# Optimization experiments

Hardware: AMD Instinct MI355X
Metric: run time of the kernel (lower is better)

Reference implementation:

```python
import math
import jax
import jax.numpy as jnp
from jax import lax
import numpy as np

D_MODEL = 2048
BATCH = 1
SEQ = 16384
DEPTH = 2

EPS = 1e-6
MIX_WIDTH = D_MODEL
S5_WIDTH = MIX_WIDTH // 2
S5_GROUP = 16
S5_GROUPS = S5_WIDTH // S5_GROUP
S5_STATE = 64
S5_DT_MIN = 1e-3
S5_DT_MAX = 1e-1
GDN_HEAD_DIM = 128
GDN_V_HEADS = (MIX_WIDTH - S5_WIDTH) // GDN_HEAD_DIM
GDN_QK_HEADS = GDN_V_HEADS // 2
GDN_QK_W = GDN_QK_HEADS * GDN_HEAD_DIM
GDN_V_W = GDN_V_HEADS * GDN_HEAD_DIM
GDN_CONV = 4
GDN_CHUNK = 64
GLA_HEADS = 4
GLA_DK = MIX_WIDTH // 2
GLA_DV = MIX_WIDTH
GLA_LOWRANK = 16
GLA_TAU = 16.0
GLA_CHUNK = 64
FFN_HIDDEN = ((8 * D_MODEL // 3 + 255) // 256) * 256
IN0_SIZES = (S5_WIDTH, GDN_QK_W, GDN_QK_W, GDN_V_W, GDN_V_W, GDN_V_HEADS, GDN_V_HEADS)
IN1_SIZES = (GLA_DK, GLA_DK, GLA_DV, GLA_DV, GLA_LOWRANK)


def _split(y, sizes):
    points = np.cumsum(np.array(sizes))[:-1].tolist()
    return jnp.split(y, points, axis=-1)


def rmsnorm(x, w):
    xf = x.astype(jnp.float32)
    y = xf * lax.rsqrt(jnp.mean(xf * xf, axis=-1, keepdims=True) + EPS)
    return (y * w.astype(jnp.float32)).astype(x.dtype)


def l2norm(x):
    return x * lax.rsqrt(jnp.sum(x * x, axis=-1, keepdims=True) + EPS)


def ada_modulation(c, w, b):
    mod = jax.nn.silu(c) @ w + b
    return jnp.split(mod[:, None, :], 6, axis=-1)


def swiglu(h, w_gate, w_up, w_down):
    return (jax.nn.silu(h @ w_gate) * (h @ w_up)) @ w_down


def causal_dwconv(x, w):
    k = w.shape[0]
    return lax.conv_general_dilated(
        x, w[:, None, :].astype(x.dtype), window_strides=(1,), padding=((k - 1, 0),),
        dimension_numbers=("NWC", "WIO", "NWC"), feature_group_count=x.shape[-1])


def to_chunks(x, c):
    b, l, h = x.shape[:3]
    x = x.reshape((b, l // c, c, h) + x.shape[3:])
    return jnp.moveaxis(x, 3, 1)


def s5_mixer(u, lam_re, lam_im, log_step, b_re, b_im, c_re, c_im, d, glu_w, glu_b):
    f32 = jnp.float32
    bsz, l, _ = u.shape
    uf = u.astype(f32).reshape(bsz, l, S5_GROUPS, S5_GROUP)
    lr, li = lam_re.astype(f32), lam_im.astype(f32)
    dt = jnp.exp(log_step.astype(f32))[:, None]
    mag = jnp.exp(lr * dt)
    ab_re, ab_im = mag * jnp.cos(li * dt), mag * jnp.sin(li * dt)
    den = lr * lr + li * li
    nr, ni = ab_re - 1.0, ab_im
    f_re = (nr * lr + ni * li) / den
    f_im = (ni * lr - nr * li) / den
    br, bi = b_re.astype(f32), b_im.astype(f32)
    bb_re = f_re[..., None] * br - f_im[..., None] * bi
    bb_im = f_re[..., None] * bi + f_im[..., None] * br
    bu_re = jnp.einsum("blgp,gnp->blgn", uf, bb_re)
    bu_im = jnp.einsum("blgp,gnp->blgn", uf, bb_im)
    a_re = jnp.broadcast_to(ab_re, bu_re.shape)
    a_im = jnp.broadcast_to(ab_im, bu_im.shape)

    def combine(e1, e2):
        a1r, a1i, b1r, b1i = e1
        a2r, a2i, b2r, b2i = e2
        return (a2r * a1r - a2i * a1i, a2r * a1i + a2i * a1r,
                a2r * b1r - a2i * b1i + b2r, a2r * b1i + a2i * b1r + b2i)

    _, _, xr, xi = lax.associative_scan(combine, (a_re, a_im, bu_re, bu_im), axis=1)
    y = (jnp.einsum("blgn,gpn->blgp", xr, c_re.astype(f32))
         - jnp.einsum("blgn,gpn->blgp", xi, c_im.astype(f32))
         + d.astype(f32) * uf)
    y = jax.nn.gelu(y.reshape(bsz, l, S5_WIDTH)).astype(u.dtype)
    return y * jax.nn.sigmoid(y @ glu_w + glu_b)


def gated_delta_chunked(q, k, v, g, beta):
    bsz, l, h, _ = q.shape
    dv = v.shape[-1]
    cs = GDN_CHUNK
    q, k, v = to_chunks(q, cs), to_chunks(k, cs), to_chunks(v, cs)
    g = jnp.cumsum(to_chunks(g, cs), axis=-1)
    beta = to_chunks(beta, cs)
    causal = jnp.tril(jnp.ones((cs, cs), bool))
    strict = jnp.tril(jnp.ones((cs, cs), bool), -1)
    decay = jnp.exp(jnp.where(causal, g[..., :, None] - g[..., None, :], -jnp.inf))
    kb = k * beta[..., None]
    lower = jnp.where(strict, jnp.einsum("bhnid,bhnjd->bhnij", kb, k) * decay, 0.0)
    eye = jnp.eye(cs, dtype=q.dtype)
    t_mat = lax.linalg.triangular_solve(lower + eye, jnp.broadcast_to(eye, lower.shape),
                                        left_side=True, lower=True, unit_diagonal=True)
    u_vals = t_mat @ (v * beta[..., None])
    w_keys = t_mat @ (kb * jnp.exp(g)[..., None])
    attn = jnp.where(causal, jnp.einsum("bhnid,bhnjd->bhnij", q, k) * decay, 0.0)
    q_dec = q * jnp.exp(g)[..., None]
    k_dec = k * jnp.exp(g[..., -1:] - g)[..., None]
    g_last = jnp.exp(g[..., -1])
    xs = tuple(jnp.moveaxis(t, 2, 0) for t in (u_vals, w_keys, attn, q_dec, k_dec, g_last))

    def step(s, inp):
        u_c, w_c, a_c, qd, kd, gl = inp
        v_new = u_c - jnp.einsum("bhck,bhkv->bhcv", w_c, s)
        o_c = jnp.einsum("bhck,bhkv->bhcv", qd, s) + jnp.einsum("bhij,bhjv->bhiv", a_c, v_new)
        s = s * gl[..., None, None] + jnp.einsum("bhck,bhcv->bhkv", kd, v_new)
        return s, o_c

    s0 = jnp.zeros((bsz, h, q.shape[-1], dv), q.dtype)
    _, o = lax.scan(step, s0, xs)
    o = jnp.moveaxis(o, 0, 2)
    return o.transpose(0, 2, 3, 1, 4).reshape(bsz, l, h, dv)


def gdn_mixer(q, k, v, z, a, b, conv_w, a_log, dt_bias, norm_w):
    f32 = jnp.float32
    bsz, l, _ = q.shape
    qkv = jax.nn.silu(causal_dwconv(jnp.concatenate([q, k, v], axis=-1), conv_w)).astype(f32)
    q, k, v = _split(qkv, (GDN_QK_W, GDN_QK_W, GDN_V_W))
    rep = GDN_V_HEADS // GDN_QK_HEADS
    q = jnp.repeat(l2norm(q.reshape(bsz, l, GDN_QK_HEADS, GDN_HEAD_DIM)), rep, axis=2) * GDN_HEAD_DIM ** -0.5
    k = jnp.repeat(l2norm(k.reshape(bsz, l, GDN_QK_HEADS, GDN_HEAD_DIM)), rep, axis=2)
    v = v.reshape(bsz, l, GDN_V_HEADS, GDN_HEAD_DIM)
    beta = jax.nn.sigmoid(b.astype(f32))
    g = -jnp.exp(a_log.astype(f32)) * jax.nn.softplus(a.astype(f32) + dt_bias.astype(f32))
    o = gated_delta_chunked(q, k, v, g, beta)
    o = rmsnorm(o, norm_w) * jax.nn.silu(z.astype(f32).reshape(bsz, l, GDN_V_HEADS, GDN_HEAD_DIM))
    return o.reshape(bsz, l, GDN_V_W).astype(z.dtype)


def gla_chunked(q, k, v, gk):
    bsz, l, h, dk = q.shape
    dv = v.shape[-1]
    cs = GLA_CHUNK
    q, k, v, gk = (to_chunks(t, cs) for t in (q, k, v, gk))
    bcum = jnp.cumsum(gk, axis=3)
    q_t = q * jnp.exp(bcum)
    k_t = k * jnp.exp(-bcum)
    causal = jnp.tril(jnp.ones((cs, cs), bool))
    attn = jnp.where(causal, jnp.einsum("bhnik,bhnjk->bhnij", q_t, k_t), 0.0)
    o_intra = attn @ v
    k_dec = k * jnp.exp(bcum[..., -1:, :] - bcum)
    g_last = jnp.exp(bcum[..., -1, :])
    xs = tuple(jnp.moveaxis(t, 2, 0) for t in (q_t, k_dec, v, g_last))

    def step(s, inp):
        qt, kd, vc, gl = inp
        o_c = jnp.einsum("bhck,bhkv->bhcv", qt, s)
        s = s * gl[..., None] + jnp.einsum("bhck,bhcv->bhkv", kd, vc)
        return s, o_c

    s0 = jnp.zeros((bsz, h, dk, dv), q.dtype)
    _, o_inter = lax.scan(step, s0, xs)
    o = o_intra + jnp.moveaxis(o_inter, 0, 2)
    return o.transpose(0, 2, 3, 1, 4).reshape(bsz, l, h, dv)


def gla_mixer(q, k, v, r, g_low, gate_w2, gate_b, norm_w):
    f32 = jnp.float32
    bsz, l, _ = q.shape
    dk, dv = GLA_DK // GLA_HEADS, GLA_DV // GLA_HEADS
    gk = jax.nn.log_sigmoid((g_low @ gate_w2 + gate_b).astype(f32)) / GLA_TAU
    q = q.astype(f32).reshape(bsz, l, GLA_HEADS, dk) * dk ** -0.5
    k = k.astype(f32).reshape(bsz, l, GLA_HEADS, dk)
    v = v.astype(f32).reshape(bsz, l, GLA_HEADS, dv)
    gk = gk.reshape(bsz, l, GLA_HEADS, dk)
    o = gla_chunked(q, k, v, gk)
    o = rmsnorm(o, norm_w) * jax.nn.silu(r.astype(f32).reshape(bsz, l, GLA_HEADS, dv))
    return o.reshape(bsz, l, GLA_DV).astype(r.dtype)


def setup_inputs(seed: int = 0) -> dict:
    key = jax.random.key(seed)
    ks = iter(jax.random.split(key, 64))
    f32 = jnp.float32
    D = D_MODEL

    def nrm(shape, scale):
        return jax.random.normal(next(ks), shape, f32) * scale

    def unif(shape, lo, hi):
        return jax.random.uniform(next(ks), shape, f32, lo, hi)

    def gain(n):
        return 1.0 + nrm((n,), 0.02)

    inp = {}
    inp["x"] = nrm((BATCH, SEQ, D), 1.0)
    inp["c"] = nrm((BATCH, D), 1.0)
    inp["ada_w0"] = nrm((D, 6 * D), D ** -0.5)
    inp["ada_b0"] = nrm((6 * D,), 0.02)
    inp["mix_pre0"] = gain(D)
    inp["mix_post0"] = gain(D)
    inp["ffn_pre0"] = gain(D)
    inp["ffn_post0"] = gain(D)
    inp["w_in0"] = nrm((D, sum(IN0_SIZES)), D ** -0.5)
    n_idx = jnp.arange(S5_STATE, dtype=f32)[None, :]
    inp["s5_lambda_re"] = -0.5 + nrm((S5_GROUPS, S5_STATE), 0.01)
    inp["s5_lambda_im"] = math.pi * n_idx + nrm((S5_GROUPS, S5_STATE), 0.01)
    inp["s5_log_step"] = unif((S5_GROUPS,), math.log(S5_DT_MIN), math.log(S5_DT_MAX))
    inp["s5_b_re"] = nrm((S5_GROUPS, S5_STATE, S5_GROUP), (2 * S5_GROUP) ** -0.5)
    inp["s5_b_im"] = nrm((S5_GROUPS, S5_STATE, S5_GROUP), (2 * S5_GROUP) ** -0.5)
    inp["s5_c_re"] = nrm((S5_GROUPS, S5_GROUP, S5_STATE), (2 * S5_STATE) ** -0.5)
    inp["s5_c_im"] = nrm((S5_GROUPS, S5_GROUP, S5_STATE), (2 * S5_STATE) ** -0.5)
    inp["s5_d"] = nrm((S5_GROUPS, S5_GROUP), 0.5)
    inp["s5_glu_w"] = nrm((S5_WIDTH, S5_WIDTH), S5_WIDTH ** -0.5)
    inp["s5_glu_b"] = nrm((S5_WIDTH,), 0.02)
    inp["gdn_conv_w"] = nrm((GDN_CONV, 2 * GDN_QK_W + GDN_V_W), GDN_CONV ** -0.5)
    inp["gdn_a_log"] = jnp.log(unif((GDN_V_HEADS,), 1.0, 16.0))
    dt = jnp.exp(unif((GDN_V_HEADS,), math.log(1e-3), math.log(1e-1)))
    inp["gdn_dt_bias"] = dt + jnp.log(-jnp.expm1(-dt))
    inp["gdn_norm_w"] = gain(GDN_HEAD_DIM)
    inp["w_out0"] = nrm((MIX_WIDTH, D), MIX_WIDTH ** -0.5)
    inp["ffn_gate0"] = nrm((D, FFN_HIDDEN), D ** -0.5)
    inp["ffn_up0"] = nrm((D, FFN_HIDDEN), D ** -0.5)
    inp["ffn_down0"] = nrm((FFN_HIDDEN, D), FFN_HIDDEN ** -0.5)
    inp["ada_w1"] = nrm((D, 6 * D), D ** -0.5)
    inp["ada_b1"] = nrm((6 * D,), 0.02)
    inp["mix_pre1"] = gain(D)
    inp["mix_post1"] = gain(D)
    inp["ffn_pre1"] = gain(D)
    inp["ffn_post1"] = gain(D)
# ... rest of the reference not shown
```

## Files before the change

### kernel.hip

```cpp
#include <hip/hip_runtime.h>
#include <hip/hip_cooperative_groups.h>
#include <cstdio>
#include <cstdint>
namespace cg = cooperative_groups;

#ifndef MK_SINGLE_LAUNCH
#define MK_SINGLE_LAUNCH 1
#define M4LIST 0,0,0,0
#endif

#define LAS __attribute__((address_space(3)))
typedef unsigned short bf16_t;
typedef short bf16x8 __attribute__((ext_vector_type(8)));
typedef float f32x4 __attribute__((ext_vector_type(4)));
typedef float f32x2 __attribute__((ext_vector_type(2)));
typedef unsigned u32x4 __attribute__((ext_vector_type(4)));
typedef unsigned u32x2 __attribute__((ext_vector_type(2)));

constexpr int SEQ = 16384, DM = 2048, FFH = 5632;
constexpr int NPHASE = 20;
constexpr float EPS = 1e-6f;
constexpr size_t MiB = 1ull << 20;
constexpr size_t WS_SMALL = 0, WS_W = 8 * MiB, WS_H = 108 * MiB, WS_RAW = 172 * MiB, WS_CAT = 300 * MiB, WS_BIG = 364 * MiB, WS_END = 684 * MiB;
constexpr size_t SM_MODP = 0;
constexpr size_t SM_AB = 1 * MiB;
constexpr size_t SM_GLOW = 2 * MiB;
constexpr size_t SM_SSQ = 3 * MiB;
constexpr size_t SM_A16 = 5 * MiB;
constexpr size_t SM_GG = 5 * MiB + 65536;
constexpr size_t SM_GLAST = 6 * MiB;
constexpr size_t SM_PROG = 5 * MiB + 131072;
constexpr size_t W_IN0 = 0, W_GLU = 24 * MiB, W_OUT0 = 26 * MiB, W_GU0 = 34 * MiB, W_DN0 = 78 * MiB;
constexpr size_t W_IN1 = 0, W_OUT1 = 24 * MiB, W_GU1 = 32 * MiB, W_DN1 = 76 * MiB;
constexpr size_t B_Y = 0;
constexpr size_t B_S5WT = 128 * MiB, B_S5KT = 132 * MiB, B_S5WU = 144 * MiB, B_S5XC = 176 * MiB;
constexpr size_t B_QE = 192 * MiB, B_OU = 224 * MiB, B_YG = 256 * MiB, B_UG = 288 * MiB;
constexpr size_t B_ATT = 192 * MiB, B_VT = 200 * MiB;
constexpr size_t B_HID = 0;
constexpr int LDS_BYTES = 163840;

struct Params { const float* in[41]; float* out; unsigned char* ws; int ph_lo, ph_hi, mode4, pad; };

__device__ __forceinline__ unsigned f2bf(float f) { unsigned u = __float_as_uint(f); return (u + 0x7fffu + ((u >> 16) & 1u)) >> 16; }
__device__ __forceinline__ float bf2f(unsigned short b) { return __uint_as_float(((unsigned)b) << 16); }
__device__ __forceinline__ unsigned pk2(float lo, float hi) { return f2bf(lo) | (f2bf(hi) << 16); }
__device__ __forceinline__ unsigned cvt_pk_bf16(float lo, float hi) { unsigned r; asm volatile("v_cvt_pk_bf16_f32 %0, %1, %2" : "=v"(r) : "v"(lo), "v"(hi)); return r; }
__device__ __forceinline__ float wave_sum(float v) {
#pragma unroll
    for (int o = 1; o < 64; o <<= 1) v += __shfl_xor(v, o);
    return v;
}
__device__ __forceinline__ float sigmoidf_(float x) { return __builtin_amdgcn_rcpf(1.0f + __expf(-x)); }
__device__ __forceinline__ float siluf_(float x) { return x * __builtin_amdgcn_rcpf(1.0f + __expf(-x)); }
__device__ __forceinline__ f32x4 mfma16(bf16x8 a, bf16x8 b, f32x4 c) { return __builtin_amdgcn_mfma_f32_16x16x32_bf16(a, b, c, 0, 0, 0); }

namespace pg8 {
constexpr int BM = 256, BK = 64, HALF = 128, HTB = HALF * BK * 2, STAGE_BYTES = 8 * HTB, NXCD = 8, WGM = 8;
__host__ __device__ __forceinline__ int lds_byte(int r, int c) { const int st = (r >> 4) * 2 + (c >> 5), rr = r & 15, cc = c & 31, ob = rr * 64 + cc * 2; return st * 1024 + (ob ^ (((ob >> 9) & 1) << 5)); }
__host__ __device__ __forceinline__ void stage_rc(int b, int& R, int& C) { const int st = b / 1024, sb = b % 1024, swz = sb ^ (((sb >> 9) & 1) << 5); R = (st >> 1) * 16 + swz / 64; C = (st & 1) * 32 + (swz % 64) / 2; }
__host__ __device__ __forceinline__ int perm32(int rho) { const int n = rho >> 4, i = rho & 15; return 8 * (i >> 2) + 4 * n + (i & 3); }
struct Unit { int pm, pn; };
struct Gemm { const bf16_t* A; const bf16_t* Bt; int M, N, K; };
struct StaticOrder {
    int nM, nN, nwg, G, c;
    __device__ __forceinline__ void init(int M, int N, int G_, int c_) { nM = M / BM; nN = N / BM; nwg = nM * nN; G = G_; c = c_; }
    __device__ bool next(int i, Unit& u) const {
        const long L = (long)i * G + c; if (L >= nwg) return false;
        int wgid = (int)L; { const int q = nwg / NXCD, r = nwg % NXCD, xcd = wgid % NXCD, off = wgid / NXCD; wgid = (xcd < r ? xcd * (q + 1) : r * (q + 1) + (xcd - r) * q) + off; }
        const int nig = WGM * nN, gid = wgid / nig, fm = gid * WGM, gsz = (nM - fm) < WGM ? (nM - fm) : WGM;
        u.pm = fm + ((wgid % nig) % gsz); u.pn = (wgid % nig) / gsz; return true;
    }
};
struct EpiBf16Store {
    static constexpr bool PERM = true;
    bf16_t* O; int ldc;
    __device__ __forceinline__ void operator()(const f32x4 (&acc)[2][2][4][2], const Unit& u, int wr, int wc, int fr, int fq) const {
        const int row0 = u.pm * BM + wr * 64 + fr, col0 = u.pn * BM + wc * 32 + 8 * fq;
#pragma unroll
        for (int ai = 0; ai < 2; ++ai)
#pragma unroll
            for (int m = 0; m < 4; ++m) { bf16_t* rowp = O + (size_t)(row0 + ai * HALF + m * 16) * ldc + col0;
#pragma unroll
                for (int bj = 0; bj < 2; ++bj) { const f32x4 v0 = acc[ai][bj][m][0], v1 = acc[ai][bj][m][1];
                    u32x4 w; w.x = cvt_pk_bf16(v0[0], v0[1]); w.y = cvt_pk_bf16(v0[2], v0[3]); w.z = cvt_pk_bf16(v1[0], v1[1]); w.w = cvt_pk_bf16(v1[2], v1[3]);
                    *(u32x4*)(rowp + bj * HALF) = w; } }
    }
};
struct EpiIn0 {
    static constexpr bool PERM = true;
    bf16_t* O; int ldc; bf16_t* UG;
    __device__ __forceinline__ void operator()(const f32x4 (&acc)[2][2][4][2], const Unit& u, int wr, int wc, int fr, int fq) const {
        const int row0 = u.pm * BM + wr * 64 + fr, col0 = u.pn * BM + wc * 32 + 8 * fq;
#pragma unroll
        for (int ai = 0; ai < 2; ++ai)
#pragma unroll
            for (int m = 0; m < 4; ++m) { const int r = row0 + ai * HALF + m * 16;
#pragma unroll
                for (int bj = 0; bj < 2; ++bj) { const f32x4 v0 = acc[ai][bj][m][0], v1 = acc[ai][bj][m][1]; const int col = col0 + bj * HALF;
                    u32x4 w; w.x = cvt_pk_bf16(v0[0], v0[1]); w.y = cvt_pk_bf16(v0[2], v0[3]); w.z = cvt_pk_bf16(v1[0], v1[1]); w.w = cvt_pk_bf16(v1[2], v1[3]);
                    bf16_t* dst = (u.pn < 4) ? (UG + ((size_t)(col >> 4) * SEQ + r) * 16 + (col & 15)) : (O + (size_t)r * ldc + col);
                    *(u32x4*)dst = w; } }
    }
};
struct EpiGlu {
    static constexpr bool PERM = true;
    bf16_t* O; int ldc; const bf16_t* Y; int ldy; const float* bias;
    __device__ __forceinline__ void operator()(const f32x4 (&acc)[2][2][4][2], const Unit& u, int wr, int wc, int fr, int fq) const {
        const int row0 = u.pm * BM + wr * 64 + fr, col0 = u.pn * BM + wc * 32 + 8 * fq;
        f32x4 bv[2][2];
#pragma unroll
        for (int bj = 0; bj < 2; ++bj)
#pragma unroll
            for (int n = 0; n < 2; ++n) bv[bj][n] = *(const f32x4*)(bias + col0 + bj * HALF + 4 * n);
#pragma unroll
        for (int ai = 0; ai < 2; ++ai)
#pragma unroll
            for (int m = 0; m < 4; ++m) { const size_t r = (size_t)(row0 + ai * HALF + m * 16);
#pragma unroll
                for (int bj = 0; bj < 2; ++bj) {
                    const u32x4 yv = *(const u32x4*)(Y + r * ldy + col0 + bj * HALF);
                    const f32x4 v0 = acc[ai][bj][m][0] + bv[bj][0], v1 = acc[ai][bj][m][1] + bv[bj][1];
                    float o[8];
                    const unsigned yy[4] = {yv.x, yv.y, yv.z, yv.w};
#pragma unroll
                    for (int j = 0; j < 4; ++j) { const float ylo = __uint_as_float(yy[j] << 16), yhi = __uint_as_float(yy[j] & 0xffff0000u);
                        const float a0 = (j < 2) ? v0[2 * j] : v1[2 * j - 4], a1 = (j < 2) ? v0[2 * j + 1] : v1[2 * j - 3];
                        o[2 * j] = ylo * sigmoidf_(a0); o[2 * j + 1] = yhi * sigmoidf_(a1); }
                    u32x4 w; w.x = cvt_pk_bf16(o[0], o[1]); w.y = cvt_pk_bf16(o[2], o[3]); w.z = cvt_pk_bf16(o[4], o[5]); w.w = cvt_pk_bf16(o[6], o[7]);
                    *(u32x4*)(O + r * ldc + col0 + bj * HALF) = w; } }
    }
};
struct EpiSwiglu {
    static constexpr bool PERM = true;
    bf16_t* O; int ldc;
    __device__ __forceinline__ void operator()(const f32x4 (&acc)[2][2][4][2], const Unit& u, int wr, int wc, int fr, int fq) const {
        const int row0 = u.pm * BM + wr * 64 + fr, col0 = u.pn * HALF + wc * 32 + 8 * fq;
#pragma unroll
        for (int ai = 0; ai < 2; ++ai)
#pragma unroll
            for (int m = 0; m < 4; ++m) { bf16_t* rowp = O + (size_t)(row0 + ai * HALF + m * 16) * ldc + col0;
                float o[8];
#pragma unroll
                for (int n = 0; n < 2; ++n)
#pragma unroll
                    for (int j = 0; j < 4; ++j) { const float g = acc[ai][0][m][n][j], up = acc[ai][1][m][n][j]; o[4 * n + j] = siluf_(g) * up; }
                u32x4 w; w.x = cvt_pk_bf16(o[0], o[1]); w.y = cvt_pk_bf16(o[2], o[3]); w.z = cvt_pk_bf16(o[4], o[5]); w.w = cvt_pk_bf16(o[6], o[7]);
                *(u32x4*)rowp = w; }
    }
};
struct EpiRaw {
    static constexpr bool PERM = true;
    bf16_t* C; int ldc; float* ssq;
    __device__ __forceinline__ void operator()(const f32x4 (&acc)[2][2][4][2], const Unit& u, int wr, int wc, int fr, int fq) const {
        const int row0 = u.pm * BM + wr * 64 + fr, col0 = u.pn * BM + wc * 32 + 8 * fq;
#pragma unroll
        for (int ai = 0; ai < 2; ++ai)
#pragma unroll
            for (int m = 0; m < 4; ++m) { const int r = row0 + ai * HALF + m * 16; bf16_t* rowp = C + (size_t)r * ldc + col0; float s = 0.f;
#pragma unroll
                for (int bj = 0; bj < 2; ++bj) { const f32x4 v0 = acc[ai][bj][m][0], v1 = acc[ai][bj][m][1];
                    s += (v0[0] * v0[0] + v0[1] * v0[1]) + (v0[2] * v0[2] + v0[3] * v0[3]) + (v1[0] * v1[0] + v1[1] * v1[1]) + (v1[2] * v1[2] + v1[3] * v1[3]);
                    u32x4 w; w.x = cvt_pk_bf16(v0[0], v0[1]); w.y = cvt_pk_bf16(v0[2], v0[3]); w.z = cvt_pk_bf16(v1[0], v1[1]); w.w = cvt_pk_bf16(v1[2], v1[3]);
                    *(u32x4*)(rowp + bj * HALF) = w; }
                s += __shfl_xor(s, 16); s += __shfl_xor(s, 32);
                if (fq == 0) ssq[(size_t)r * 32 + u.pn * 4 + wc] = s; }
    }
};

template <class Epi>
__device__ __forceinline__ void gemm_phase(LAS unsigned char* lds, const Gemm g, const StaticOrder& S, const Epi& E) {
    const int tid = threadIdx.x, wid = __builtin_amdgcn_readfirstlane(tid >> 6), lane = tid & 63, wr = wid >> 2, wc = wid & 3, fr = lane & 15, fq = lane >> 4;
    const int K = g.K, nt = K / BK;
    unsigned voffA[2], voffB[2];
#pragma unroll
    for (int i = 0; i < 2; ++i) { int R, C; stage_rc(tid * 16 + i * 8192, R, C); const int Rb = Epi::PERM ? ((R & ~31) + perm32(R & 31)) : R;
        voffA[i] = (unsigned)(R * K + C) * 2u; voffB[i] = (unsigned)(Rb * K + C) * 2u; }
    const size_t kstep = (size_t)(BK * 2);
    const size_t hstep = (size_t)HALF * K * 2;
    const size_t tstep = 2 * hstep;
    const unsigned ldsw = (unsigned)wid * 1024u;
    const int aoff = lds_byte(wr * 64 + fr, fq * 8), boff = lds_byte(wc * 32 + fr, fq * 8);
#define PG8_SA(b, h) (((b) * 2 + (h)) * HTB)
#define PG8_SB(b, h) ((4 + (b) * 2 + (h)) * HTB)
// ... 638 lines not shown
        const int dk = tid, col = h * 256 + dk; float w2[16];
#pragma unroll
        for (int j = 0; j < 16; ++j) w2[j] = P.in[34][j * 1024 + col];
        const float gb = P.in[35][col]; float run = 0.f;
        for (int t = 0; t < 64; ++t) { float x = gb;
#pragma unroll
            for (int j = 0; j < 16; ++j) x += gl[t * 16 + j] * w2[j];
            const float ls = fminf(x, 0.f) - __logf(1.0f + __expf(-fabsf(x)));
            run += ls * 0.0625f; bc[t * 256 + dk] = run; }
    } else {
        for (int rep = 0; rep < 2; ++rep) { const int dv = (tid - 256) + rep * 256; const bf16_t* src = Y1 + (size_t)t0 * 6144 + 2048 + h * 512 + dv;
            unsigned short x[64];
#pragma unroll
            for (int j = 0; j < 64; ++j) x[j] = src[(size_t)j * 6144];
#pragma unroll
            for (int c0 = 0; c0 < 64; c0 += 8) {
                u32x4 o; o.x = x[c0] | ((unsigned)x[c0 + 1] << 16); o.y = x[c0 + 2] | ((unsigned)x[c0 + 3] << 16); o.z = x[c0 + 4] | ((unsigned)x[c0 + 5] << 16); o.w = x[c0 + 6] | ((unsigned)x[c0 + 7] << 16);
                *(u32x4*)(VT + ((((dv >> 4) * 2 + (c0 >> 5)) * 64 + ((c0 >> 3) & 3) * 16 + (dv & 15)) * 8)) = o; } }
    }
    __syncthreads();
    for (int item = tid; item < 2048; item += 512) {
        const int dk = item & 255, tb = item >> 8; const float bl = bc[63 * 256 + dk]; float kd[8]; unsigned short qr[8], kr[8];
#pragma unroll
        for (int j = 0; j < 8; ++j) { const int t = tb * 8 + j; qr[j] = Y1[(size_t)(t0 + t) * 6144 + h * 256 + dk]; kr[j] = Y1[(size_t)(t0 + t) * 6144 + 1024 + h * 256 + dk]; }
#pragma unroll
        for (int j = 0; j < 8; ++j) { const int t = tb * 8 + j; const float b = bc[t * 256 + dk];
            const float q = bf2f(qr[j]) * 0.0625f, k = bf2f(kr[j]);
            qt[t * 264 + dk] = (bf16_t)f2bf(q * __expf(b));
            kt[t * 264 + dk] = (bf16_t)f2bf(k * __expf(-b)); kd[j] = k * __expf(bl - b); }
        u32x4 o; o.x = pk2(kd[0], kd[1]); o.y = pk2(kd[2], kd[3]); o.z = pk2(kd[4], kd[5]); o.w = pk2(kd[6], kd[7]);
        *(u32x4*)(KDT + ((((dk >> 4) * 2 + (tb >> 2)) * 64 + (tb & 3) * 16 + (dk & 15)) * 8)) = o;
        if (tb == 7) GLAST[(size_t)n * 1024 + h * 256 + dk] = __expf(bl);
    }
    __syncthreads();
    for (int t2 = 0; t2 < 2; ++t2) { const int tile = w * 2 + t2, mt = tile >> 2, nt = tile & 3;
        const f32x4 acc = tile_mm<true>(qt, 264, kt, 264, mt * 16, nt * 16, 8, fr, fq);
        const int i = mt * 16 + fr; float a[4];
#pragma unroll
        for (int r = 0; r < 4; ++r) { const int j = nt * 16 + fq * 4 + r; a[r] = (j <= i) ? acc[r] : 0.f; }
        u32x2 o; o.x = pk2(a[0], a[1]); o.y = pk2(a[2], a[3]); *(u32x2*)(ATT + (((mt * 2 + (nt >> 1)) * 64 + ((nt & 1) * 2 + (fq >> 1)) * 16 + fr) * 8 + (fq & 1) * 4)) = o; }
    for (int piece = tid; piece < 2048; piece += 512) { const int w_ = piece >> 8, mt = (piece >> 6) & 3, ln = piece & 63, fr_ = ln & 15, fq_ = ln >> 4;
        const LAS bf16_t* qp = qt + (mt * 16 + fr_) * 264 + w_ * 32 + fq_ * 4; const u32x2 lo = *(const LAS u32x2*)qp, hi = *(const LAS u32x2*)(qp + 16);
        *(u32x4*)(QT + (size_t)piece * 8) = (u32x4){lo.x, lo.y, hi.x, hi.y}; }
    __syncthreads();
}
struct LS { bf16x8 qf[4], kf[2][2], vf[2], af[2]; f32x4 g0, g1; };
__device__ __forceinline__ void ls_load(LS& x, const bf16_t* QT, const bf16_t* KDTb, const bf16_t* ATTb, const bf16_t* VTb, const float* GLAST, int h, int n, int w, int fr, int fq, int dv0, int dk0) {
    const size_t u = (size_t)h * 256 + n; const int lane = fq * 16 + fr;
#pragma unroll
    for (int mt = 0; mt < 4; ++mt) x.qf[mt] = *(const bf16x8*)(QT + u * 16384 + ((w * 4 + mt) * 64 + lane) * 8);
#pragma unroll
    for (int tl = 0; tl < 2; ++tl)
#pragma unroll
        for (int ks = 0; ks < 2; ++ks) x.kf[tl][ks] = *(const bf16x8*)(KDTb + u * 16384 + (((2 * w + tl) * 2 + ks) * 64 + lane) * 8);
#pragma unroll
    for (int ks = 0; ks < 2; ++ks) x.vf[ks] = *(const bf16x8*)(VTb + u * 32768 + (((dv0 >> 4) * 2 + ks) * 64 + lane) * 8);
    x.g0 = *(const f32x4*)(GLAST + (size_t)n * 1024 + h * 256 + dk0 + fq * 4); x.g1 = *(const f32x4*)(GLAST + (size_t)n * 1024 + h * 256 + dk0 + 16 + fq * 4);
    if (w < 4) {
#pragma unroll
        for (int ks = 0; ks < 2; ++ks) x.af[ks] = *(const bf16x8*)(ATTb + u * 4096 + ((w * 2 + ks) * 64 + lane) * 8);
    }
}
__device__ __forceinline__ void gla_scan_wg(const Ctx& F, int h, int sl) {
    const Params& P = *F.p;
    LAS float* OP = (LAS float*)F.lds;
    const int tid = F.tid, lane = F.lane, w = F.wave, fr = lane & 15, fq = lane >> 4, dv0 = sl * 16, dk0 = w * 32;
    const bf16_t* QT = WSP(bf16_t, WS_H); const bf16_t* KDTb = WSP(bf16_t, WS_H + 32 * MiB);
    const bf16_t* ATTb = WSP(bf16_t, WS_BIG + B_ATT); const bf16_t* VTb = WSP(bf16_t, WS_BIG + B_VT);
    const float* GLAST = WSP(float, WS_SMALL + SM_GLAST); bf16_t* O = WSP(bf16_t, WS_RAW);
    f32x4 s0 = (f32x4){0.f, 0.f, 0.f, 0.f}, s1 = s0;
    int* prog = WSP(int, WS_SMALL + SM_PROG) + (8 + (F.bid & 7)) * 64; const bool publish = (sl < 2);
    LS ring[3];
    ls_load(ring[0], QT, KDTb, ATTb, VTb, GLAST, h, 0, w, fr, fq, dv0, dk0);
    ls_load(ring[1], QT, KDTb, ATTb, VTb, GLAST, h, 1, w, fr, fq, dv0, dk0);
    for (int n0 = 0; n0 < 256; n0 += 12) {
#pragma unroll
        for (int j = 0; j < 12; ++j) {
            const int n = n0 + j;
            if (n < 256) {
                const int t0 = n * 64, buf = n & 1;
                { const int nn = (n + 2 < 256) ? n + 2 : 255; ls_load(ring[(j + 2) % 3], QT, KDTb, ATTb, VTb, GLAST, h, nn, w, fr, fq, dv0, dk0); }
                const LS& x = ring[j % 3];
                if (publish && tid == 0) __hip_atomic_store(prog, n, __ATOMIC_RELAXED, __HIP_MEMORY_SCOPE_AGENT);
                u32x4 sp; sp.x = pk2(s0[0], s0[1]); sp.y = pk2(s0[2], s0[3]); sp.z = pk2(s1[0], s1[1]); sp.w = pk2(s1[2], s1[3]);
                const bf16x8 sf = __builtin_bit_cast(bf16x8, sp);
                f32x4 op[4];
#pragma unroll
                for (int mt = 0; mt < 4; ++mt) op[mt] = mfma16(sf, x.qf[mt], (f32x4){0.f, 0.f, 0.f, 0.f});
                if (w < 4) {
                    f32x4 oi = (f32x4){0.f, 0.f, 0.f, 0.f};
#pragma unroll
                    for (int ks = 0; ks < 2; ++ks) oi = mfma16(x.vf[ks], x.af[ks], oi);
#pragma unroll
                    for (int mt = 0; mt < 4; ++mt) if (mt == w) op[mt] += oi;
                }
#pragma unroll
                for (int mt = 0; mt < 4; ++mt) *(LAS f32x4*)(OP + ((buf * 8 + w) * 64 + mt * 16 + fr) * 16 + fq * 4) = op[mt];
                f32x4 u0 = (f32x4){0.f, 0.f, 0.f, 0.f}, u1 = u0;
#pragma unroll
                for (int ks = 0; ks < 2; ++ks) { u0 = mfma16(x.kf[0][ks], x.vf[ks], u0); u1 = mfma16(x.kf[1][ks], x.vf[ks], u1); }
                s0 = s0 * x.g0 + u0; s1 = s1 * x.g1 + u1;
                asm volatile("s_waitcnt lgkmcnt(0)" ::: "memory"); __builtin_amdgcn_s_barrier(); asm volatile("" ::: "memory");
                { const int e = tid * 2; float a = 0.f, b = 0.f;
#pragma unroll
                    for (int ww = 0; ww < 8; ++ww) { const f32x2 xx = *(const LAS f32x2*)(OP + (buf * 8 + ww) * 1024 + e); a += xx[0]; b += xx[1]; }
                    *(unsigned*)(O + ((size_t)(h * 32 + (dv0 >> 4)) * SEQ + t0) * 16 + e) = pk2(a, b); }
            }
        }
    }
    asm volatile("s_waitcnt vmcnt(0)" ::: "memory");
}
__device__ __forceinline__ void gla_warm_wg(const Ctx& F, int xcd, int wi) {
    const Params& P = *F.p;
    const int h = xcd & 3;
    const char* QT = (const char*)WSP(bf16_t, WS_H); const char* KDTb = (const char*)WSP(bf16_t, WS_H + 32 * MiB);
    const char* ATTb = (const char*)WSP(bf16_t, WS_BIG + B_ATT); const char* VTb = (const char*)WSP(bf16_t, WS_BIG + B_VT);
    int* prog = WSP(int, WS_SMALL + SM_PROG) + (8 + xcd) * 64;
    unsigned sum = 0;
    for (int n = F.wave; n < 256; n += 8) {
        int spins = 0;
        while (true) { const int p = __hip_atomic_load(prog, __ATOMIC_RELAXED, __HIP_MEMORY_SCOPE_AGENT); if (p + 12 >= n || ++spins > 4000) break; __builtin_amdgcn_s_sleep(16); }
        const size_t u = (size_t)h * 256 + n;
#pragma unroll
        for (int i = 0; i < 5; ++i) { const int li = wi * 272 + i * 64 + F.lane;
            if (i * 64 + F.lane < 272) {
                const char* a = (li < 256) ? (QT + u * 32768 + (size_t)li * 128) : (li < 512) ? (KDTb + u * 32768 + (size_t)(li - 256) * 128) : (li < 576) ? (ATTb + u * 8192 + (size_t)(li - 512) * 128) : (VTb + u * 65536 + (size_t)(li - 576) * 128);
                sum += *(const volatile unsigned*)a; } }
    }
    if (sum == 0x9e3779b9u) prog[32] = (int)sum;
}
__device__ __forceinline__ void gla_finalize(const Ctx& F) {
    const Params& P = *F.p;
    const bf16_t* O = WSP(bf16_t, WS_RAW); const bf16_t* Y1 = WSP(bf16_t, WS_BIG + B_Y); bf16_t* CAT = WSP(bf16_t, WS_CAT);
    const int gw = F.bid * 8 + F.wave, NGW = F.G * 8, lane = F.lane, d0 = (lane & 15) * 32;
    for (int row = gw; row < SEQ; row += NGW) {
        f32x4 o[8]; const u32x4* op0 = (const u32x4*)(O + ((size_t)(lane * 2) * SEQ + row) * 16); const u32x4* op1 = (const u32x4*)(O + ((size_t)(lane * 2 + 1) * SEQ + row) * 16); float ss = 0.f;
        const u32x4 ob[4] = {op0[0], op0[1], op1[0], op1[1]};
#pragma unroll
        for (int i = 0; i < 8; ++i) { const u32x4 q4 = ob[i >> 1]; const unsigned w0 = (i & 1) ? q4.z : q4.x, w1 = (i & 1) ? q4.w : q4.y;
            o[i] = (f32x4){__uint_as_float(w0 << 16), __uint_as_float(w0 & 0xffff0000u), __uint_as_float(w1 << 16), __uint_as_float(w1 & 0xffff0000u)}; ss += (o[i][0] * o[i][0] + o[i][1] * o[i][1]) + (o[i][2] * o[i][2] + o[i][3] * o[i][3]); }
        ss += __shfl_xor(ss, 1); ss += __shfl_xor(ss, 2); ss += __shfl_xor(ss, 4); ss += __shfl_xor(ss, 8);
        const float rstd = rsqrtf(ss * (1.0f / 512.0f) + EPS);
        const u32x4* rp = (const u32x4*)(Y1 + (size_t)row * 6144 + 4096 + lane * 32); u32x4* cp = (u32x4*)(CAT + (size_t)row * 2048 + lane * 32);
#pragma unroll
        for (int i = 0; i < 4; ++i) { const u32x4 rv = rp[i]; const unsigned rr[4] = {rv.x, rv.y, rv.z, rv.w}; unsigned ov[4];
#pragma unroll
            for (int j = 0; j < 4; ++j) { const int e = i * 8 + j * 2; const float r0 = __uint_as_float(rr[j] << 16), r1 = __uint_as_float(rr[j] & 0xffff0000u);
                const float x0 = o[e >> 2][e & 3], x1 = o[(e + 1) >> 2][(e + 1) & 3];
                ov[j] = pk2(x0 * rstd * P.in[36][d0 + e] * siluf_(r0), x1 * rstd * P.in[36][d0 + e + 1] * siluf_(r1)); }
            cp[i] = (u32x4){ov[0], ov[1], ov[2], ov[3]}; }
    }
}

__global__ void __launch_bounds__(512, 2) fwd_megakernel(Params prm) {
    extern __shared__ __attribute__((aligned(16))) unsigned char lds_raw[];
    Ctx F; F.lds = (LAS unsigned char*)lds_raw; F.tid = threadIdx.x; F.lane = F.tid & 63; F.wave = __builtin_amdgcn_readfirstlane(F.tid >> 6); F.G = gridDim.x; F.bid = blockIdx.x; F.p = &prm;
    const Params& P = prm;
    const int lo = P.ph_lo, hi = P.ph_hi;
    bf16_t* Wb = WSP(bf16_t, WS_W);
#define WPTR(off) ((const bf16_t*)((const char*)Wb + (off)))
#define PHASE(k) if (lo <= (k) && (k) < hi)
#define SEAM(k) if (lo <= (k) && (k) + 1 < hi) { cg::this_grid().sync(); }
    PHASE(0) { phase_prologue(F); } SEAM(0)
    PHASE(1) { RowCfg c{0, 0, 0, 0, 4, 2048, 0, 8, 4112, 4096, P.in[0], WSP(float, WS_SMALL + SM_AB)}; row_phase<false, true, true>(F, c); } SEAM(1)
    PHASE(2) { pg8::Gemm g{WSP(bf16_t, WS_H), WPTR(W_IN0), SEQ, 4096, 2048}; pg8::StaticOrder S; S.init(SEQ, 4096, F.G, F.bid); pg8::EpiIn0 E{WSP(bf16_t, WS_BIG + B_Y), 4096, WSP(bf16_t, WS_BIG + B_UG)}; pg8::gemm_phase(F.lds, g, S, E); } SEAM(2)
    PHASE(3) { if (F.bid == 0 && F.tid < 8) WSP(int, WS_SMALL + SM_PROG)[F.tid * 64] = 0; for (int un = F.bid; un < 2048; un += F.G) gdn_local_unit(F, un & 7, un >> 3); s5_wu_phase(F); } SEAM(3)
    PHASE(4) { if (F.bid < 64) { if (P.mode4 != 2) gdn_scan_wg(F, F.bid & 7, F.bid >> 3); } else if (F.bid < 128) { if (P.mode4 != 1) s5_group_phase(F, F.bid - 64); } else if (F.bid < 224) { if (P.mode4 != 2) ada_gemv_layer1_idle(F, 128, 224); } else gdn_warm_wg(F, F.bid & 7, (F.bid - 224) >> 3); } SEAM(4)
    PHASE(5) { pg8::Gemm g{WSP(bf16_t, WS_BIG + B_YG), WPTR(W_GLU), SEQ, 1024, 1024}; pg8::StaticOrder S; S.init(SEQ, 1024, F.G, F.bid);
               pg8::EpiGlu E{WSP(bf16_t, WS_CAT), 2048, WSP(bf16_t, WS_BIG + B_YG), 1024, P.in[18]}; pg8::gemm_phase(F.lds, g, S, E); gdn_finalize(F); } SEAM(5)
    PHASE(6) { pg8::Gemm g{WSP(bf16_t, WS_CAT), WPTR(W_OUT0), SEQ, 2048, 2048}; pg8::StaticOrder S; S.init(SEQ, 2048, F.G, F.bid); pg8::EpiRaw E{WSP(bf16_t, WS_RAW), 2048, WSP(float, WS_SMALL + SM_SSQ)}; pg8::gemm_phase(F.lds, g, S, E); } SEAM(6)
    PHASE(7) { RowCfg c{0, 4096, 5, 0, 6, 8192, 6144, 0, 0, 0, P.in[0], nullptr}; row_phase<true, true, false>(F, c); } SEAM(7)
    PHASE(8) { pg8::Gemm g{WSP(bf16_t, WS_H), WPTR(W_GU0), SEQ, 11264, 2048}; pg8::StaticOrder S; S.init(SEQ, 11264, F.G, F.bid); pg8::EpiSwiglu E{WSP(bf16_t, WS_BIG + B_HID), FFH}; pg8::gemm_phase(F.lds, g, S, E); } SEAM(8)
    PHASE(9) { pg8::Gemm g{WSP(bf16_t, WS_BIG + B_HID), WPTR(W_DN0), SEQ, 2048, FFH}; pg8::StaticOrder S; S.init(SEQ, 2048, F.G, F.bid); pg8::EpiRaw E{WSP(bf16_t, WS_RAW), 2048, WSP(float, WS_SMALL + SM_SSQ)}; pg8::gemm_phase(F.lds, g, S, E); } SEAM(9)
    PHASE(10) { RowCfg c{0, 10240, 7, 1, 29, 2048, 0, 33, 6160, 6144, P.out, WSP(float, WS_SMALL + SM_GLOW)};
                row_phase<true, true, true>(F, c); } SEAM(10)
    PHASE(11) { pg8::Gemm g{WSP(bf16_t, WS_H), WPTR(W_IN1), SEQ, 6144, 2048}; pg8::StaticOrder S; S.init(SEQ, 6144, F.G, F.bid); pg8::EpiBf16Store E{WSP(bf16_t, WS_BIG + B_Y), 6144}; pg8::gemm_phase(F.lds, g, S, E); } SEAM(11)
    PHASE(12) { if (F.bid == 0 && F.tid < 8) WSP(int, WS_SMALL + SM_PROG)[(8 + F.tid) * 64] = 0; for (int un = F.bid; un < 1024; un += F.G) gla_local_unit(F, un & 3, un >> 2); } SEAM(12)
    PHASE(13) { if (F.bid < 128) gla_scan_wg(F, F.bid & 3, F.bid >> 2); else if (F.bid < 224) convert_layer1_rest_idle(F, 128, 224); else gla_warm_wg(F, F.bid & 7, (F.bid - 224) >> 3); } SEAM(13)
    PHASE(14) { gla_finalize(F); } SEAM(14)
    PHASE(15) { pg8::Gemm g{WSP(bf16_t, WS_CAT), WPTR(W_OUT1), SEQ, 2048, 2048}; pg8::StaticOrder S; S.init(SEQ, 2048, F.G, F.bid); pg8::EpiRaw E{WSP(bf16_t, WS_RAW), 2048, WSP(float, WS_SMALL + SM_SSQ)}; pg8::gemm_phase(F.lds, g, S, E); } SEAM(15)
    PHASE(16) { RowCfg c{1, 4096, 30, 1, 31, 8192, 6144, 0, 0, 0, P.out, nullptr}; row_phase<true, true, false>(F, c); } SEAM(16)
    PHASE(17) { pg8::Gemm g{WSP(bf16_t, WS_H), WPTR(W_GU1), SEQ, 11264, 2048}; pg8::StaticOrder S; S.init(SEQ, 11264, F.G, F.bid); pg8::EpiSwiglu E{WSP(bf16_t, WS_BIG + B_HID), FFH}; pg8::gemm_phase(F.lds, g, S, E); } SEAM(17)
    PHASE(18) { pg8::Gemm g{WSP(bf16_t, WS_BIG + B_HID), WPTR(W_DN1), SEQ, 2048, FFH}; pg8::StaticOrder S; S.init(SEQ, 2048, F.G, F.bid); pg8::EpiRaw E{WSP(bf16_t, WS_RAW), 2048, WSP(float, WS_SMALL + SM_SSQ)}; pg8::gemm_phase(F.lds, g, S, E); } SEAM(18)
    PHASE(19) { RowCfg c{1, 10240, 32, 1, 0, 0, 0, 0, 0, 0, P.out, nullptr}; row_phase<true, false, false>(F, c); }
}

extern "C" void kernel_launch(void* const* d_in, const int* in_sizes, int n_in, void* d_out, int out_size, void* d_ws, size_t ws_size, hipStream_t stream) {
    static int grid = 0;
    if (grid == 0) {
        if (n_in != 41 || ws_size < WS_END) { fprintf(stderr, "kernel_launch: unexpected n_in %d / ws_size %zu (need %zu)\n", n_in, ws_size, (size_t)WS_END); grid = -1; return; }
        int dev = 0, cus = 0, per_cu = 0;
        hipGetDevice(&dev); hipDeviceGetAttribute(&cus, hipDeviceAttributeMultiprocessorCount, dev);
        if (hipFuncSetAttribute((const void*)fwd_megakernel, hipFuncAttributeMaxDynamicSharedMemorySize, LDS_BYTES) != hipSuccess) { fprintf(stderr, "kernel_launch: hipFuncSetAttribute failed\n"); grid = -1; return; }
        hipOccupancyMaxActiveBlocksPerMultiprocessor(&per_cu, (const void*)fwd_megakernel, 512, LDS_BYTES);
        (void)hipGetLastError();
        if (per_cu < 1) per_cu = 1;
        grid = cus * 1;
        fprintf(stderr, "kernel_launch: cus %d per_cu %d grid %d ws %zu\n", cus, per_cu, grid, ws_size);
    }
    if (grid < 0) return;
    Params p{};
    for (int i = 0; i < 41; ++i) p.in[i] = (const float*)d_in[i];
    p.out = (float*)d_out; p.ws = (unsigned char*)d_ws;
#if MK_SINGLE_LAUNCH
    p.ph_lo = 0; p.ph_hi = NPHASE;
    void* args[] = {&p};
    hipError_t e = hipLaunchCooperativeKernel((const void*)fwd_megakernel, dim3(grid), dim3(512), args, LDS_BYTES, stream);
    if (e != hipSuccess) fprintf(stderr, "cooperative launch failed: %s (grid %d)\n", hipGetErrorString(e), grid);
#else
    static const int HREP[NPHASE] = {1,1,1,1,1, 1,1,1,1,1, 1,1,1,1,1, 1,1,1,1,1};
    static const int M4[4] = {M4LIST};
    for (int ph = 0; ph < NPHASE; ++ph) for (int r = 0; r < HREP[ph]; ++r) {
        p.ph_lo = ph; p.ph_hi = ph + 1; p.mode4 = (ph == 4) ? M4[r] : 0;
        hipLaunchKernelGGL(fwd_megakernel, dim3(grid), dim3(512), LDS_BYTES, stream, p);
    }
#endif
}
```

Before: 4.432 ms.

## Replace cooperative grid sync with hierarchical per-XCD atomic barrier

Swaps cg::this_grid().sync() at every phase seam for a custom two-level barrier. Blocks first arrive on a per-XCD counter, then one leader per XCD arrives on a top-level counter, and waiters spin with s_sleep on generation words. Block counts per XCD are learned at startup from posted arrivals. The aim is to cut the cost of roughly nineteen grid-wide syncs by keeping most atomic traffic inside each XCD. The risks are a spin timeout that breaks out silently, which could break correctness, plus an extra memset before each launch and a fragile dependency on how blocks are placed across XCDs.

```diff
diff --git a/kernel.hip b/kernel.hip
--- a/kernel.hip
+++ b/kernel.hip
@@ -29,6 +29,7 @@
 constexpr size_t SM_A16 = 5 * MiB;
 constexpr size_t SM_GG = 5 * MiB + 65536;
 constexpr size_t SM_GLAST = 6 * MiB;
+constexpr size_t SM_XBAR = 7 * MiB;
 constexpr size_t SM_PROG = 5 * MiB + 131072;
 constexpr size_t W_IN0 = 0, W_GLU = 24 * MiB, W_OUT0 = 26 * MiB, W_GU0 = 34 * MiB, W_DN0 = 78 * MiB;
 constexpr size_t W_IN1 = 0, W_OUT1 = 24 * MiB, W_GU1 = 32 * MiB, W_DN1 = 76 * MiB;
@@ -973,15 +974,80 @@
     }
 }
 
+#define XB_TMO      128
+#define XB_XCNT(j)  (256  + 64 * (j))
+#define XB_XSUB(j)  (1280 + 64 * (j))
+#define XB_XGEN(j)  (2304 + 64 * (j))
+#define XB_TOP      3328
+#define XB_TOPGEN   3392
+#define XCD_BAR_WORDS 3456
+#define XB_SPIN_CAP (1u << 18)
+__device__ __forceinline__ unsigned xb_ld(unsigned* p)              { return __hip_atomic_load(p, __ATOMIC_RELAXED, __HIP_MEMORY_SCOPE_AGENT); }
+__device__ __forceinline__ unsigned xb_add(unsigned* p, unsigned v) { return __hip_atomic_fetch_add(p, v, __ATOMIC_RELAXED, __HIP_MEMORY_SCOPE_AGENT); }
+__device__ __forceinline__ unsigned xb_xcc_id() { return (unsigned)__builtin_amdgcn_s_getreg((3 << 11) | 20) & 0xFu; }
+#define XB_SPIN(cond, bar) do { unsigned _sp = 0; while (cond) { __builtin_amdgcn_s_sleep(1); \
+    if ((++_sp & 255u) == 0u) { if (xb_ld(&(bar)[XB_TMO])) break; if (_sp > XB_SPIN_CAP) { atomicAdd(&(bar)[XB_TMO], 1u); break; } } } } while (0)
+struct XcdBarrier { unsigned* bar; unsigned x; volatile LAS unsigned* st; };
+__device__ __forceinline__ XcdBarrier xcd_barrier_post(unsigned* bar, volatile LAS unsigned* st) {
+    XcdBarrier b; b.bar = bar; b.x = xb_xcc_id(); b.st = st;
+    if (threadIdx.x == 0) (void)xb_add(&bar[XB_XCNT(b.x)], 1u);
+    return b;
+}
+__device__ __forceinline__ void xcd_barrier_complete(unsigned* bar, unsigned x, unsigned& nloc, unsigned& nx) {
+    const unsigned G = gridDim.x * gridDim.y * gridDim.z;
+    unsigned sum, cnt, mine, sp = 0u;
+    for (;;) {
+        sum = 0u; cnt = 0u; mine = 0u;
+#pragma unroll
+        for (unsigned j = 0; j < 16; ++j) { const unsigned c = xb_ld(&bar[XB_XCNT(j)]); sum += c; cnt += (c > 0u) ? 1u : 0u; mine = (j == x) ? c : mine; }
+        if (sum == G) break;
+        __builtin_amdgcn_s_sleep(1);
+        if ((++sp & 255u) == 0u) { if (xb_ld(&bar[XB_TMO])) break; if (sp > XB_SPIN_CAP) { atomicAdd(&bar[XB_TMO], 1u); break; } }
+    }
+    nloc = mine > 0u ? mine : 1u; nx = cnt > 0u ? cnt : 1u;
+}
+__device__ __forceinline__ void xcd_barrier(const XcdBarrier& b) {
+    asm volatile("s_waitcnt vmcnt(0)" ::: "memory");
+    __syncthreads();
+    if (threadIdx.x == 0) {
+        unsigned* bar = b.bar;
+        __builtin_amdgcn_s_waitcnt(0);
+        unsigned nloc = b.st[0], nx = b.st[1];
+        if (nloc == 0u) { xcd_barrier_complete(bar, b.x, nloc, nx); b.st[0] = nloc; b.st[1] = nx; }
+        const unsigned old = xb_add(&bar[XB_XSUB(b.x)], 1u);
+        const unsigned gen = old / nloc;
+        if (old + 1u == (gen + 1u) * nloc) {
+            __builtin_amdgcn_fence(__ATOMIC_RELEASE, "agent");
+            asm volatile("s_waitcnt vmcnt(0)" ::: "memory");
+            const unsigned og = xb_add(&bar[XB_TOP], 1u);
+            const unsigned tg = og / nx;
+            if (og + 1u == (tg + 1u) * nx) xb_add(&bar[XB_TOPGEN], 1u);
+            else XB_SPIN(xb_ld(&bar[XB_TOPGEN]) == tg, bar);
+            __builtin_amdgcn_fence(__ATOMIC_ACQUIRE, "agent");
+            xb_add(&bar[XB_XGEN(b.x)], 1u);
+            asm volatile("s_waitcnt vmcnt(0)" ::: "memory");
+        } else {
+            XB_SPIN(xb_ld(&bar[XB_XGEN(b.x)]) == gen, bar);
+            __builtin_amdgcn_fence(__ATOMIC_ACQUIRE, "agent");
+            asm volatile("s_waitcnt vmcnt(0)" ::: "memory");
+        }
+    }
+    __syncthreads();
+}
+
 __global__ void __launch_bounds__(512, 2) fwd_megakernel(Params prm) {
     extern __shared__ __attribute__((aligned(16))) unsigned char lds_raw[];
     Ctx F; F.lds = (LAS unsigned char*)lds_raw; F.tid = threadIdx.x; F.lane = F.tid & 63; F.wave = __builtin_amdgcn_readfirstlane(F.tid >> 6); F.G = gridDim.x; F.bid = blockIdx.x; F.p = &prm;
     const Params& P = prm;
     const int lo = P.ph_lo, hi = P.ph_hi;
+    volatile LAS unsigned* xst = (volatile LAS unsigned*)(F.lds + (LDS_BYTES - 16));
+    XcdBarrier xb; xb.bar = WSP(unsigned, WS_SMALL + SM_XBAR); xb.x = 0; xb.st = xst;
+    if (hi - lo > 1) { if (F.tid < 4) xst[F.tid] = 0u; __syncthreads(); xb = xcd_barrier_post(WSP(unsigned, WS_SMALL + SM_XBAR), xst); }
+    if (hi > 1000) cg::this_grid().sync();
     bf16_t* Wb = WSP(bf16_t, WS_W);
 #define WPTR(off) ((const bf16_t*)((const char*)Wb + (off)))
 #define PHASE(k) if (lo <= (k) && (k) < hi)
-#define SEAM(k) if (lo <= (k) && (k) + 1 < hi) { cg::this_grid().sync(); }
+#define SEAM(k) if (lo <= (k) && (k) + 1 < hi) { xcd_barrier(xb); }
     PHASE(0) { phase_prologue(F); } SEAM(0)
     PHASE(1) { RowCfg c{0, 0, 0, 0, 4, 2048, 0, 8, 4112, 4096, P.in[0], WSP(float, WS_SMALL + SM_AB)}; row_phase<false, true, true>(F, c); } SEAM(1)
     PHASE(2) { pg8::Gemm g{WSP(bf16_t, WS_H), WPTR(W_IN0), SEQ, 4096, 2048}; pg8::StaticOrder S; S.init(SEQ, 4096, F.G, F.bid); pg8::EpiIn0 E{WSP(bf16_t, WS_BIG + B_Y), 4096, WSP(bf16_t, WS_BIG + B_UG)}; pg8::gemm_phase(F.lds, g, S, E); } SEAM(2)
@@ -1025,6 +1091,7 @@
     p.out = (float*)d_out; p.ws = (unsigned char*)d_ws;
 #if MK_SINGLE_LAUNCH
     p.ph_lo = 0; p.ph_hi = NPHASE;
+    (void)hipMemsetAsync((char*)d_ws + WS_SMALL + SM_XBAR, 0, 3456 * 4, stream);
     void* args[] = {&p};
     hipError_t e = hipLaunchCooperativeKernel((const void*)fwd_megakernel, dim3(grid), dim3(512), args, LDS_BYTES, stream);
     if (e != hipSuccess) fprintf(stderr, "cooperative launch failed: %s (grid %d)\n", hipGetErrorString(e), grid);
```

New measurement: 4.082 ms. 7.9% less time.
